# Performance work log

Hardware: AMD Instinct MI355X
Metric: run time of the kernel (lower is better)

## Reference

```python
import jax, jax.numpy as jnp
from jax import lax

D_MODEL = 4096
BATCH = 1
SEQ = 16384
DEPTH = 1

MIX_WIDTH = D_MODEL
POOL_WIDTH = D_MODEL // 4
POOL_WINDOWS = (2, 4, 8, 16)
POOL_GROUPS = len(POOL_WINDOWS)
POOL_GROUP_DIM = POOL_WIDTH // POOL_GROUPS
HEAD_DIM = 128
N_HEADS = (MIX_WIDTH - POOL_WIDTH) // HEAD_DIM
N_KV = 4
HPG = N_HEADS // N_KV
KV_WIDTH = N_KV * HEAD_DIM
ROT_DIM = HEAD_DIM // 4
ROPE_THETA = 500000.0
CMP_LEN = 32
CMP_STRIDE = 16
CMP_HIDDEN = 256
SLC_LEN = 64
SLC_TOPK = 16
WIN = 512
Q_BLOCK = 128
D_FF = 11008
CONV_W = 3
PLE_DIM = 256
EPS = 1e-6
NEG = -1e30
BIG = 1e9
OFF_Q = POOL_WIDTH
OFF_KV = OFF_Q + N_HEADS * HEAD_DIM
OFF_G = OFF_KV + 6 * KV_WIDTH
IN_WIDTH = OFF_G + 3 * N_HEADS


def rms_norm(x, w):
    xf = x.astype(jnp.float32)
    y = xf * lax.rsqrt(jnp.mean(xf * xf, axis=-1, keepdims=True) + EPS)
    return (y * w.astype(jnp.float32)).astype(x.dtype)


def rope_partial(x, pos):
    half = ROT_DIM // 2
    inv = ROPE_THETA ** (-jnp.arange(0, ROT_DIM, 2, dtype=jnp.float32) / ROT_DIM)
    ang = pos.astype(jnp.float32)[..., None] * inv
    cos = jnp.cos(ang)[:, :, None, :].astype(x.dtype)
    sin = jnp.sin(ang)[:, :, None, :].astype(x.dtype)
    x1 = x[..., :half]
    x2 = x[..., half:ROT_DIM]
    return jnp.concatenate([x1 * cos - x2 * sin, x2 * cos + x1 * sin, x[..., ROT_DIM:]], axis=-1)


def masked_softmax(s, mask):
    s = jnp.where(mask, s.astype(jnp.float32), NEG)
    return jax.nn.softmax(s, axis=-1) * mask.astype(jnp.float32)


def pool_mixer(u, w_pool, scale):
    B, S, _ = u.shape
    ug = u.reshape(B, S, POOL_GROUPS, POOL_GROUP_DIM).astype(jnp.float32)
    t1 = jnp.arange(1, S + 1, dtype=jnp.float32)
    outs = []
    for gi, w in enumerate(POOL_WINDOWS):
        ch = ug[:, :, gi]
        c = jnp.cumsum(ch, axis=1)
        prev = jnp.pad(c, ((0, 0), (w, 0), (0, 0)))[:, :S]
        cnt = jnp.minimum(t1, float(w))[None, :, None]
        outs.append((c - prev) / cnt - ch)
    m = jnp.stack(outs, axis=2).astype(u.dtype)
    y = jnp.einsum("bsgc,gcd->bsgd", m, w_pool).reshape(B, S, POOL_WIDTH)
    return y * scale


def compress_blocks(kv, pos_emb, w1, w2):
    B, S = kv.shape[:2]
    n_cmp = (S - CMP_LEN) // CMP_STRIDE + 1
    idx = jnp.arange(n_cmp)[:, None] * CMP_STRIDE + jnp.arange(CMP_LEN)[None, :]
    blocks = kv[:, idx] + pos_emb[None, None, :, None, :]
    blocks = blocks.transpose(0, 1, 3, 2, 4).reshape(B, n_cmp, N_KV, CMP_LEN * HEAD_DIM)
    return jax.nn.gelu(blocks @ w1) @ w2


def nsa_attention(q, k_cmp, v_cmp, k_slc, v_slc, k_win, v_win, gates):
    B, S = q.shape[:2]
    n_cmp = k_cmp.shape[1]
    n_slc = S // SLC_LEN
    topk = min(SLC_TOPK, n_slc)
    r = SLC_LEN // CMP_STRIDE
    c = CMP_LEN // CMP_STRIDE
    scale = HEAD_DIM ** -0.5
    cmp_end = jnp.arange(n_cmp) * CMP_STRIDE + CMP_LEN - 1
    kb = k_slc.reshape(B, n_slc, SLC_LEN, N_KV, HEAD_DIM).transpose(0, 3, 1, 2, 4)
    vb = v_slc.reshape(B, n_slc, SLC_LEN, N_KV, HEAD_DIM).transpose(0, 3, 1, 2, 4)
    kw = jnp.pad(k_win, ((0, 0), (WIN, 0), (0, 0), (0, 0)))
    vw = jnp.pad(v_win, ((0, 0), (WIN, 0), (0, 0), (0, 0)))
    bi = jnp.arange(B)[:, None, None, None]
    gi = jnp.arange(N_KV)[None, :, None, None]
    blk_ids = jnp.arange(n_slc)
    pad_imp = r * n_slc + 4 - n_cmp

    def block(qb):
        s0 = qb * Q_BLOCK
        t = s0 + jnp.arange(Q_BLOCK)
        qx = lax.dynamic_slice_in_dim(q, s0, Q_BLOCK, axis=1).reshape(B, Q_BLOCK, N_KV, HPG, HEAD_DIM)
        s_c = jnp.einsum("bqghd,bngd->bghqn", qx, k_cmp) * scale
        p_c = masked_softmax(s_c, cmp_end[None, :] <= t[:, None])
        o_c = jnp.einsum("bghqn,bngd->bqghd", p_c.astype(v_cmp.dtype), v_cmp)
        imp = jnp.pad(p_c.sum(axis=2), ((0, 0), (0, 0), (0, 0), (0, pad_imp)))
        imp_slc = jnp.zeros(imp.shape[:3] + (n_slc,), jnp.float32)
        for m in range(r):
            for n in range(c):
                o = m + n
                imp_slc = imp_slc + imp[..., o:o + r * n_slc:r]
        cur = (t // SLC_LEN)[:, None]
        jj = blk_ids[None, :]
        forced = (jj == 0) | (jj == cur) | (jj == cur - 1)
        sel = jnp.where(jj > cur, NEG, jnp.where(forced, BIG, imp_slc))
        _, idx = lax.top_k(sel, topk)
        ks = kb[bi, gi, idx].reshape(B, N_KV, Q_BLOCK, topk * SLC_LEN, HEAD_DIM)
        vs = vb[bi, gi, idx].reshape(B, N_KV, Q_BLOCK, topk * SLC_LEN, HEAD_DIM)
        kpos = (idx[..., None] * SLC_LEN + jnp.arange(SLC_LEN)).reshape(B, N_KV, 1, Q_BLOCK, topk * SLC_LEN)
        s_s = jnp.einsum("bqghd,bgqkd->bghqk", qx, ks) * scale
        p_s = masked_softmax(s_s, kpos <= t[None, None, None, :, None])
        o_s = jnp.einsum("bghqk,bgqkd->bqghd", p_s.astype(vs.dtype), vs)
        kband = lax.dynamic_slice_in_dim(kw, s0, WIN + Q_BLOCK, axis=1)
        vband = lax.dynamic_slice_in_dim(vw, s0, WIN + Q_BLOCK, axis=1)
        kp = s0 - WIN + jnp.arange(WIN + Q_BLOCK)
        m_w = (kp[None, :] <= t[:, None]) & (kp[None, :] > t[:, None] - WIN) & (kp[None, :] >= 0)
        s_w = jnp.einsum("bqghd,bkgd->bghqk", qx, kband) * scale
        p_w = masked_softmax(s_w, m_w)
        o_w = jnp.einsum("bghqk,bkgd->bqghd", p_w.astype(vband.dtype), vband)
        g = lax.dynamic_slice_in_dim(gates, s0, Q_BLOCK, axis=1)
        shp = (B, Q_BLOCK, N_HEADS, HEAD_DIM)
        out = (g[..., 0:1] * o_c.reshape(shp) + g[..., 1:2] * o_s.reshape(shp)
               + g[..., 2:3] * o_w.reshape(shp))
        return out.reshape(B, Q_BLOCK, N_HEADS * HEAD_DIM)

    out = lax.map(block, jnp.arange(S // Q_BLOCK))
    return out.transpose(1, 0, 2, 3).reshape(B, S, N_HEADS * HEAD_DIM)


def causal_dwconv(a, w, b):
    S = a.shape[1]
    ap = jnp.pad(a, ((0, 0), (CONV_W - 1, 0), (0, 0)))
    y = b
    for k in range(CONV_W):
        y = y + ap[:, k:k + S] * w[k]
    return y


def setup_inputs(seed: int = 0) -> dict:
    key = jax.random.key(seed)
    ks = jax.random.split(key, 32)

    def nrm(k, shape, s):
        return jax.random.normal(k, shape, jnp.float32) * s

    def gain(k, shape):
        return 1.0 + 0.02 * jax.random.normal(k, shape, jnp.float32)

    L = DEPTH
    return {
        "x": nrm(ks[0], (BATCH, SEQ, D_MODEL), 1.0),
        "p": nrm(ks[1], (DEPTH, BATCH, SEQ, PLE_DIM), 1.0),
        "positions": jnp.broadcast_to(jnp.arange(SEQ, dtype=jnp.int32)[None, :], (BATCH, SEQ)),
        "norm1_w": gain(ks[2], (L, D_MODEL)),
        "w_in": nrm(ks[3], (L, D_MODEL, IN_WIDTH), D_MODEL ** -0.5),
        "w_pool": nrm(ks[4], (L, POOL_GROUPS, POOL_GROUP_DIM, POOL_GROUP_DIM), POOL_GROUP_DIM ** -0.5),
        "pool_scale": gain(ks[5], (L, POOL_WIDTH)),
        "q_norm_w": gain(ks[6], (L, HEAD_DIM)),
        "k_norm_cmp_w": gain(ks[7], (L, HEAD_DIM)),
        "k_norm_slc_w": gain(ks[8], (L, HEAD_DIM)),
        "k_norm_win_w": gain(ks[9], (L, HEAD_DIM)),
        "cmp_pos_k": nrm(ks[10], (L, CMP_LEN, HEAD_DIM), 0.02),
        "cmp_pos_v": nrm(ks[11], (L, CMP_LEN, HEAD_DIM), 0.02),
        "cmp_k_w1": nrm(ks[12], (L, CMP_LEN * HEAD_DIM, CMP_HIDDEN), (CMP_LEN * HEAD_DIM) ** -0.5),
        "cmp_k_w2": nrm(ks[13], (L, CMP_HIDDEN, HEAD_DIM), CMP_HIDDEN ** -0.5),
        "cmp_v_w1": nrm(ks[14], (L, CMP_LEN * HEAD_DIM, CMP_HIDDEN), (CMP_LEN * HEAD_DIM) ** -0.5),
        "cmp_v_w2": nrm(ks[15], (L, CMP_HIDDEN, HEAD_DIM), CMP_HIDDEN ** -0.5),
        "w_o": nrm(ks[16], (L, MIX_WIDTH, D_MODEL), MIX_WIDTH ** -0.5),
        "norm2_w": gain(ks[17], (L, D_MODEL)),
        "w_ffn_in": nrm(ks[18], (L, D_MODEL, 2 * D_FF), D_MODEL ** -0.5),
        "conv_w": nrm(ks[19], (L, CONV_W, D_FF), CONV_W ** -0.5),
        "conv_b": nrm(ks[20], (L, D_FF), 0.01),
        "w_ffn_out": nrm(ks[21], (L, D_FF, D_MODEL), D_FF ** -0.5),
        "w_ple_proj": nrm(ks[22], (L, PLE_DIM, D_MODEL), PLE_DIM ** -0.5),
        "ple_norm_w": gain(ks[23], (L, D_MODEL)),
        "ple_gate_norm_w": gain(ks[24], (L, D_MODEL)),
        "w_ple_gate": nrm(ks[25], (L, D_MODEL, D_MODEL), D_MODEL ** -0.5),
    }


def reference(x, p, positions, norm1_w, w_in, w_pool, pool_scale, q_norm_w, k_norm_cmp_w, k_norm_slc_w,
              k_norm_win_w, cmp_pos_k, cmp_pos_v, cmp_k_w1, cmp_k_w2, cmp_v_w1, cmp_v_w2, w_o, norm2_w,
              w_ffn_in, conv_w, conv_b, w_ffn_out, w_ple_proj, ple_norm_w, ple_gate_norm_w, w_ple_gate):
    B, S, _ = x.shape
    n_cmp = (S - CMP_LEN) // CMP_STRIDE + 1
    cmp_end = jnp.arange(n_cmp) * CMP_STRIDE + CMP_LEN - 1
    pos_cmp = positions[:, cmp_end]
    h = x
    for i in range(DEPTH):
        xn = rms_norm(h, norm1_w[i])
        z = xn @ w_in[i]

        def kv(j):
            return z[..., OFF_KV + j * KV_WIDTH:OFF_KV + (j + 1) * KV_WIDTH].reshape(B, S, N_KV, HEAD_DIM)

        u = z[..., :POOL_WIDTH]
        q = z[..., OFF_Q:OFF_KV].reshape(B, S, N_HEADS, HEAD_DIM)
        q = rope_partial(rms_norm(q, q_norm_w[i]), positions)
        kc = compress_blocks(kv(0), cmp_pos_k[i], cmp_k_w1[i], cmp_k_w2[i])
        kc = rope_partial(rms_norm(kc, k_norm_cmp_w[i]), pos_cmp)
        vc = compress_blocks(kv(1), cmp_pos_v[i], cmp_v_w1[i], cmp_v_w2[i])
        k_s = rope_partial(rms_norm(kv(2), k_norm_slc_w[i]), positions)
        v_s = kv(3)
        k_w = rope_partial(rms_norm(kv(4), k_norm_win_w[i]), positions)
        v_w = kv(5)
        gates = jax.nn.sigmoid(z[..., OFF_G:].astype(jnp.float32)).astype(x.dtype).reshape(B, S, N_HEADS, 3)
        o_attn = nsa_attention(q, kc, vc, k_s, v_s, k_w, v_w, gates)
        o_pool = pool_mixer(u, w_pool[i], pool_scale[i])
        h = h + jnp.concatenate([o_pool, o_attn], axis=-1) @ w_o[i]
        hn = rms_norm(h, norm2_w[i])
        ab = hn @ w_ffn_in[i]
        a = causal_dwconv(ab[..., :D_FF], conv_w[i], conv_b[i])
        h = h + (jax.nn.silu(a) * ab[..., D_FF:]) @ w_ffn_out[i]
        e = rms_norm(p[i] @ w_ple_proj[i], ple_norm_w[i])
        g = jax.nn.sigmoid(rms_norm(h, ple_gate_norm_w[i]) @ w_ple_gate[i])
        h = h + e * g
    return h
```

## Files before the change

### kernel.hip

```cpp
#include <hip/hip_runtime.h>
#include <cstdio>
#include <cstdint>

#ifndef PROBE_DBL
#define PROBE_DBL 0
#endif
#define REP(k) _Pragma("unroll") for (int rep_ = 0; rep_ < 1 + ((PROBE_DBL >> (k)) & 1); ++rep_)
#ifndef MK_ONE_LAUNCH
#define MK_ONE_LAUNCH 1
#endif

#define LAS __attribute__((address_space(3)))
typedef unsigned short bf16_t;
typedef short bf16x8 __attribute__((ext_vector_type(8)));
typedef short s16x4 __attribute__((ext_vector_type(4)));
typedef float f32x2 __attribute__((ext_vector_type(2)));
typedef float f32x4 __attribute__((ext_vector_type(4)));
typedef float f32x16 __attribute__((ext_vector_type(16)));
typedef unsigned u32x2 __attribute__((ext_vector_type(2)));
typedef unsigned u32x4 __attribute__((ext_vector_type(4)));
typedef int i32x4 __attribute__((ext_vector_type(4)));
typedef int i32x8 __attribute__((ext_vector_type(8)));

constexpr int S_ = 16384, DM = 4096, INW = 7240, LDZ = 7424, POOLW = 1024, NH = 24, NKV = 4, HPG = 6, HD = 128;
constexpr int OFF_Q = 1024, OFF_KV = 4096, OFF_G = 7168, DFF = 11008, NFI = 22016, PLE = 256, NGATE = 72;
constexpr int ZROWS = S_ + 64, XNROWS = S_ + 256, CHUNK = 8192;
constexpr float EPS = 1e-6f;
constexpr float SM_C = 0.08838834764831845f * 1.4426950408889634f;
constexpr int NWAVES = 8, NTHREADS = 512;
constexpr float WG8_SCALE = 128.0f;

constexpr size_t al256(size_t x) { return (x + 255) / 256 * 256; }
constexpr size_t WS_CTL   = 0;
constexpr size_t CTL_BYTES = 262144;
constexpr size_t WS_SSQ1 = WS_CTL + 65536, WS_SSQ2 = WS_CTL + 131072, WS_SSQ3 = WS_CTL + 196608;
constexpr size_t WS_WIN   = WS_CTL + CTL_BYTES;
constexpr size_t WS_WO    = WS_WIN + al256((size_t)LDZ * DM * 2);
constexpr size_t WS_WFI   = WS_WO + al256((size_t)DM * DM * 2);
constexpr size_t WS_WFO   = WS_WFI + al256((size_t)NFI * DM * 2);
constexpr size_t WS_WG    = WS_WFO + al256((size_t)DM * DFF * 2);
constexpr size_t WS_WPLE  = WS_WG + al256((size_t)DM * DM * 2);
constexpr size_t WS_WPOOL = WS_WPLE + al256((size_t)DM * PLE * 2);
constexpr size_t WS_WC1K  = WS_WPOOL + al256((size_t)1024 * 256 * 2);
constexpr size_t WS_WC1V  = WS_WC1K + al256((size_t)256 * 4096 * 2);
constexpr size_t WS_COS   = WS_WC1V + al256((size_t)256 * 4096 * 2);
constexpr size_t WS_SIN   = WS_COS + al256((size_t)S_ * 16 * 4);
constexpr size_t WS_TAB   = WS_SIN + al256((size_t)S_ * 16 * 4);
constexpr size_t WS_XNP   = WS_TAB + 4096;
constexpr size_t WS_XN    = WS_XNP + (size_t)2 * DM * 2;
constexpr size_t WS_PB    = WS_XN + al256((size_t)XNROWS * DM * 2);
constexpr size_t WS_R     = WS_PB + al256((size_t)S_ * PLE * 2);
constexpr size_t WS_Z     = WS_R;
constexpr size_t WS_M     = WS_Z + al256((size_t)ZROWS * LDZ * 2);
constexpr size_t WS_G     = WS_M + al256((size_t)S_ * POOLW * 2);
constexpr size_t WS_H1    = WS_G + al256((size_t)S_ * NGATE * 4);
constexpr size_t WS_KC    = WS_H1 + al256((size_t)8192 * 256 * 4);
constexpr size_t WS_VC    = WS_KC + al256((size_t)4 * 1024 * 128 * 2);
constexpr size_t WS_L     = WS_VC + al256((size_t)4 * 1024 * 128 * 2);
constexpr size_t WS_OACC  = WS_L + al256((size_t)S_ * NH * 4);
constexpr size_t WS_IMPP  = WS_OACC + al256((size_t)S_ * 3072 * 4);
constexpr size_t WS_IMPF  = WS_IMPP + al256((size_t)S_ * 4 * 256 * 4);
constexpr size_t WS_BM    = WS_IMPF + al256((size_t)S_ * 4 * 256 * 4);
constexpr size_t WS_MIX   = WS_BM + al256((size_t)S_ * 4 * 8 * 4);
constexpr size_t WS_END_A = WS_MIX + al256((size_t)S_ * DM * 2);
constexpr size_t WS_ERAW  = WS_R;
constexpr size_t WS_ACT   = WS_ERAW + al256((size_t)S_ * DM * 2);
constexpr size_t WS_ERSTD = WS_ACT + al256((size_t)S_ * DFF * 2);
constexpr size_t WS_END_B = WS_ERSTD + al256((size_t)S_ * 4);
static_assert(WS_ERAW + (size_t)S_ * DM * 2 <= WS_Z + (size_t)ZROWS * LDZ * 2, "eraw must fit inside the dead z region while mix is still being read");
constexpr size_t WS_NEED  = WS_END_A > WS_END_B ? WS_END_A : WS_END_B;
static_assert(WS_MIX >= WS_END_B || true, "");

constexpr int LDS_STAGE = 131072;
constexpr int LDS_MISC  = LDS_STAGE;
constexpr int LDS_XCH   = LDS_STAGE + 64;
constexpr int LDS_BYTES = LDS_XCH + 4096;

__device__ __forceinline__ unsigned cvt_pk_bf16(float lo, float hi) { unsigned r; asm volatile("v_cvt_pk_bf16_f32 %0, %1, %2" : "=v"(r) : "v"(lo), "v"(hi)); return r; }
__device__ __forceinline__ float bf_lo(unsigned u) { return __uint_as_float(u << 16); }
__device__ __forceinline__ float bf_hi(unsigned u) { return __uint_as_float(u & 0xffff0000u); }
__device__ __forceinline__ float bf2f(bf16_t b) { return __uint_as_float(((unsigned)b) << 16); }
__device__ __forceinline__ float wave_sum(float v) {
#pragma unroll
    for (int o = 32; o >= 1; o >>= 1) v += __shfl_xor(v, o);
    return v;
}
__device__ __forceinline__ float wave_max(float v) {
#pragma unroll
    for (int o = 32; o >= 1; o >>= 1) v = fmaxf(v, __shfl_xor(v, o));
    return v;
}
__device__ __forceinline__ float sigmoidf_(float x) { return 1.0f / (1.0f + __expf(-x)); }

#define XB_TMO      128
#define XB_XCNT(j)  (256  + 64 * (j))
#define XB_XSUB(j)  (1280 + 64 * (j))
#define XB_XGEN(j)  (2304 + 64 * (j))
#define XB_TOP      3328
#define XB_TOPGEN   3392
#define XCD_BAR_WORDS 3456
#define XB_SPIN_CAP (1u << 18)
__device__ __forceinline__ unsigned xb_ld(unsigned* p)              { return __hip_atomic_load(p, __ATOMIC_RELAXED, __HIP_MEMORY_SCOPE_AGENT); }
__device__ __forceinline__ unsigned xb_add(unsigned* p, unsigned v) { return __hip_atomic_fetch_add(p, v, __ATOMIC_RELAXED, __HIP_MEMORY_SCOPE_AGENT); }
__device__ __forceinline__ unsigned xb_xcc_id() { return (unsigned)__builtin_amdgcn_s_getreg((3 << 11) | 20) & 0xFu; }
#define XB_SPIN(cond, bar) do { unsigned _sp = 0; while (cond) { __builtin_amdgcn_s_sleep(1); \
    if ((++_sp & 255u) == 0u) { if (xb_ld(&(bar)[XB_TMO])) break; if (_sp > XB_SPIN_CAP) { atomicAdd(&(bar)[XB_TMO], 1u); break; } } } } while (0)
struct XcdBarrier { unsigned* bar; unsigned x; volatile LAS unsigned* st; };
__device__ __forceinline__ XcdBarrier xcd_barrier_post(unsigned* bar, volatile LAS unsigned* st) {
    XcdBarrier b; b.bar = bar; b.x = xb_xcc_id(); b.st = st;
    if (threadIdx.x == 0) (void)xb_add(&bar[XB_XCNT(b.x)], 1u);
    return b;
}
__device__ __forceinline__ void xcd_barrier_complete(unsigned* bar, unsigned x, unsigned& nloc, unsigned& nx) {
    const unsigned G = gridDim.x * gridDim.y * gridDim.z;
    unsigned sum, cnt, mine, sp = 0u;
    for (;;) {
        sum = 0u; cnt = 0u; mine = 0u;
#pragma unroll
        for (unsigned j = 0; j < 16; ++j) { const unsigned c = xb_ld(&bar[XB_XCNT(j)]); sum += c; cnt += (c > 0u) ? 1u : 0u; mine = (j == x) ? c : mine; }
        if (sum == G) break;
        __builtin_amdgcn_s_sleep(1);
        if ((++sp & 255u) == 0u) { if (xb_ld(&bar[XB_TMO])) break; if (sp > XB_SPIN_CAP) { atomicAdd(&bar[XB_TMO], 1u); break; } }
    }
    nloc = mine > 0u ? mine : 1u; nx = cnt > 0u ? cnt : 1u;
// ... 34 lines not shown
    const float* conv_w; const float* conv_b; const float* w_ffn_out; const float* w_ple_proj; const float* ple_norm_w; const float* ple_gate_norm_w; const float* w_ple_gate;
    float* out; unsigned char* ws; int ph_lo, ph_hi;
};

namespace pg8 {
constexpr int BM = 256, BK = 64, HALF = 128, HTB = HALF * BK * 2, STAGE_BYTES = 8 * HTB, NXCD = 8, WGM = 8;
__host__ __device__ __forceinline__ int lds_byte(int r, int c) { const int st = (r >> 4) * 2 + (c >> 5), rr = r & 15, cc = c & 31, ob = rr * 64 + cc * 2; return st * 1024 + (ob ^ (((ob >> 9) & 1) << 5)); }
__host__ __device__ __forceinline__ void stage_rc(int b, int& R, int& C) { const int st = b / 1024, sb = b % 1024, swz = sb ^ (((sb >> 9) & 1) << 5); R = (st >> 1) * 16 + swz / 64; C = (st & 1) * 32 + (swz % 64) / 2; }
__host__ __device__ __forceinline__ int perm32(int rho) { const int n = rho >> 4, i = rho & 15; return 8 * (i >> 2) + 4 * n + (i & 3); }
struct Unit { int pm, pn; };

struct StaticOrder {
    int nM, nN, nwg, G, c;
    __device__ void init(int nM_, int nN_, int G_, int c_) { nM = nM_; nN = nN_; nwg = nM * nN; G = G_; c = c_; }
    __device__ bool next(int i, Unit& u) const {
        const long L = (long)i * G + c; if (L >= nwg) return false;
        int wgid = (int)L; { const int q = nwg / NXCD, r = nwg % NXCD, xcd = wgid % NXCD, off = wgid / NXCD; wgid = (xcd < r ? xcd * (q + 1) : r * (q + 1) + (xcd - r) * q) + off; }
        const int nig = WGM * nN, gid = wgid / nig, fm = gid * WGM, gsz = (nM - fm) < WGM ? (nM - fm) : WGM;
        u.pm = fm + ((wgid % nig) % gsz); u.pn = (wgid % nig) / gsz; return true;
    }
};

struct GStd {
    const char* A; const char* B; unsigned lda, ldb; int nt;
    __device__ __forceinline__ const char* a_base(const Unit& u) const { return A + (size_t)u.pm * 256 * lda * 2; }
    __device__ __forceinline__ const char* b_base(const Unit& u) const { return B + (size_t)u.pn * 256 * ldb * 2; }
    __device__ __forceinline__ size_t kpairA() const { return 256; }
};
struct GPool {
    const char* A; const char* B; unsigned lda, ldb; int nt;
    __device__ __forceinline__ const char* a_base(const Unit& u) const { return A + (size_t)u.pm * 256 * lda * 2 + (size_t)u.pn * 512; }
    __device__ __forceinline__ const char* b_base(const Unit& u) const { return B + (size_t)u.pn * 256 * ldb * 2; }
    __device__ __forceinline__ size_t kpairA() const { return 256; }
};
struct GCmp {
    const char* Z; const char* Bk; const char* Bv; unsigned lda, ldb; int nt;
    __device__ __forceinline__ const char* a_base(const Unit& u) const { const int which = u.pm >> 4, g = (u.pm >> 2) & 3, rt = u.pm & 3;
        return Z + (size_t)(OFF_KV + which * 512 + g * 128) * 2 + (size_t)rt * 256 * lda * 2; }
    __device__ __forceinline__ const char* b_base(const Unit& u) const { return (u.pm >> 4) ? Bv : Bk; }
    __device__ __forceinline__ size_t kpairA() const { return (size_t)LDZ * 2; }
};

struct EpiBf16 {
    static constexpr bool PERM = true;
    bf16_t* O; int ldc;
    __device__ __forceinline__ void operator()(const f32x4 (&acc)[2][2][4][2], const Unit& u, int wr, int wc, int fr, int fq) const {
        const int row0 = u.pm * BM + wr * 64 + fr, col0 = u.pn * BM + wc * 32 + 8 * fq;
#pragma unroll
        for (int ai = 0; ai < 2; ++ai)
#pragma unroll
            for (int m = 0; m < 4; ++m) { bf16_t* rowp = O + (size_t)(row0 + ai * HALF + m * 16) * ldc + col0;
#pragma unroll
                for (int bj = 0; bj < 2; ++bj) { const f32x4 v0 = acc[ai][bj][m][0], v1 = acc[ai][bj][m][1];
                    u32x4 w; w.x = cvt_pk_bf16(v0[0], v0[1]); w.y = cvt_pk_bf16(v0[2], v0[3]); w.z = cvt_pk_bf16(v1[0], v1[1]); w.w = cvt_pk_bf16(v1[2], v1[3]);
                    *(u32x4*)(rowp + bj * HALF) = w; } }
    }
};
struct EpiBf16Ssq {
    static constexpr bool PERM = true;
    bf16_t* O; int ldc; float* ssq;
    __device__ __forceinline__ void operator()(const f32x4 (&acc)[2][2][4][2], const Unit& u, int wr, int wc, int fr, int fq) const {
        const int row0 = u.pm * BM + wr * 64 + fr, col0 = u.pn * BM + wc * 32 + 8 * fq;
#pragma unroll
        for (int ai = 0; ai < 2; ++ai)
#pragma unroll
            for (int m = 0; m < 4; ++m) { const int row = row0 + ai * HALF + m * 16; bf16_t* rowp = O + (size_t)row * ldc + col0; float s = 0.f;
#pragma unroll
                for (int bj = 0; bj < 2; ++bj) { const f32x4 v0 = acc[ai][bj][m][0], v1 = acc[ai][bj][m][1];
                    s += v0[0] * v0[0] + v0[1] * v0[1] + v0[2] * v0[2] + v0[3] * v0[3] + v1[0] * v1[0] + v1[1] * v1[1] + v1[2] * v1[2] + v1[3] * v1[3];
                    u32x4 w; w.x = cvt_pk_bf16(v0[0], v0[1]); w.y = cvt_pk_bf16(v0[2], v0[3]); w.z = cvt_pk_bf16(v1[0], v1[1]); w.w = cvt_pk_bf16(v1[2], v1[3]);
                    *(u32x4*)(rowp + bj * HALF) = w; }
                s += __shfl_xor(s, 16); s += __shfl_xor(s, 32);
                if (fq == 0) unsafeAtomicAdd(ssq + row, s); }
    }
};
struct EpiBf16Scale {
    static constexpr bool PERM = true;
    bf16_t* O; int ldc; const float* colscale;
    __device__ __forceinline__ void operator()(const f32x4 (&acc)[2][2][4][2], const Unit& u, int wr, int wc, int fr, int fq) const {
        const int row0 = u.pm * BM + wr * 64 + fr, col0 = u.pn * BM + wc * 32 + 8 * fq;
#pragma unroll
        for (int bj = 0; bj < 2; ++bj) { const f32x4 s0 = *(const f32x4*)(colscale + col0 + bj * HALF), s1 = *(const f32x4*)(colscale + col0 + bj * HALF + 4);
#pragma unroll
            for (int ai = 0; ai < 2; ++ai)
#pragma unroll
                for (int m = 0; m < 4; ++m) { bf16_t* rowp = O + (size_t)(row0 + ai * HALF + m * 16) * ldc + col0;
                    const f32x4 v0 = acc[ai][bj][m][0] * s0, v1 = acc[ai][bj][m][1] * s1;
                    u32x4 w; w.x = cvt_pk_bf16(v0[0], v0[1]); w.y = cvt_pk_bf16(v0[2], v0[3]); w.z = cvt_pk_bf16(v1[0], v1[1]); w.w = cvt_pk_bf16(v1[2], v1[3]);
                    *(u32x4*)(rowp + bj * HALF) = w; } }
    }
};
struct EpiResF32 {
    static constexpr bool PERM = false;
    const float* base; float* C; int ldc; int row_off;
    __device__ __forceinline__ void operator()(const f32x4 (&acc)[2][2][4][2], const Unit& u, int wr, int wc, int fr, int fq) const {
        const int row0 = u.pm * BM + wr * 64 + fr + row_off, col0 = u.pn * BM + wc * 32 + 4 * fq;
#pragma unroll
        for (int ai = 0; ai < 2; ++ai)
#pragma unroll
            for (int m = 0; m < 4; ++m) { const size_t off = (size_t)(row0 + ai * HALF + m * 16) * ldc + col0;
#pragma unroll
                for (int bj = 0; bj < 2; ++bj)
#pragma unroll
                    for (int n = 0; n < 2; ++n) { const f32x4 b = *(const f32x4*)(base + off + bj * HALF + n * 16); *(f32x4*)(C + off + bj * HALF + n * 16) = b + acc[ai][bj][m][n]; }
                asm volatile("" ::: "memory"); }
    }
// ... 513 lines not shown
}
__device__ __forceinline__ void topk_task(const f32x4 pp, const f32x4 ff, unsigned* BM, int t, int g) {
    const int lane = threadIdx.x & 63;
    const int cur = t >> 6;
    unsigned nib = 0u;
    if (cur <= 15) { const int jb = lane * 4;
#pragma unroll
        for (int c = 0; c < 4; ++c) if (jb + c <= cur) nib |= 1u << c; }
    else {
        const int jb = lane * 4;
        unsigned key[4];
        {
            float fnext = __shfl_down(ff[0], 1);
            if (lane == 63) fnext = 0.f;
            const float v0 = pp[0] + ff[1], v1 = pp[1] + ff[2], v2 = pp[2] + ff[3], v3 = pp[3] + fnext;
            key[0] = (jb + 0 >= 1 && jb + 0 <= cur - 2) ? __float_as_uint(fmaxf(v0, 0.f)) + 1u : 0u;
            key[1] = (jb + 1 >= 1 && jb + 1 <= cur - 2) ? __float_as_uint(fmaxf(v1, 0.f)) + 1u : 0u;
            key[2] = (jb + 2 >= 1 && jb + 2 <= cur - 2) ? __float_as_uint(fmaxf(v2, 0.f)) + 1u : 0u;
            key[3] = (jb + 3 >= 1 && jb + 3 <= cur - 2) ? __float_as_uint(fmaxf(v3, 0.f)) + 1u : 0u;
        }
        unsigned prefix = 0u; bool exact = false;
        for (int b = 30; b >= 0; --b) {
            const unsigned trial = prefix | (1u << b);
            const int cnt = __popcll(__ballot(key[0] >= trial)) + __popcll(__ballot(key[1] >= trial)) + __popcll(__ballot(key[2] >= trial)) + __popcll(__ballot(key[3] >= trial));
            if (cnt >= 13) { prefix = trial; if (cnt == 13) { exact = true; break; } }
        }
#pragma unroll
        for (int c = 0; c < 4; ++c) if (exact ? (key[c] >= prefix) : (key[c] > prefix)) nib |= 1u << c;
        if (!exact) {
            int need = 13 - (__popcll(__ballot(key[0] > prefix)) + __popcll(__ballot(key[1] > prefix)) + __popcll(__ballot(key[2] > prefix)) + __popcll(__ballot(key[3] > prefix)));
            unsigned tie = 0u;
#pragma unroll
            for (int c = 0; c < 4; ++c) if (key[c] == prefix) tie |= 1u << c;
            for (int guard = 0; need > 0 && guard < 16; ++guard) {
                const unsigned long long any = __ballot(tie != 0u);
                if (any == 0ull) break;
                const int L = __builtin_ctzll(any);
                if (lane == L) { const unsigned low = tie & (0u - tie); nib |= low; tie ^= low; }
                --need;
            }
        }
        if (lane == 0) nib |= 1u;
        if (lane == (cur >> 2)) nib |= 1u << (cur & 3);
        if (lane == ((cur - 1) >> 2)) nib |= 1u << ((cur - 1) & 3);
    }
    unsigned x = nib << (4 * (lane & 7));
    x |= __shfl_xor(x, 1); x |= __shfl_xor(x, 2); x |= __shfl_xor(x, 4);
    if ((lane & 7) == 0) BM[((size_t)t * 4 + g) * 8 + (lane >> 3)] = x;
}
#undef KSWZ
}

template <bool FFN_REMAP = false>
__device__ __forceinline__ void convT(const float* __restrict__ src, int K, int N, bf16_t* __restrict__ dst, int ldd, LAS float* tile, int bid, int nb) {
    const int tid = threadIdx.x, tk = K >> 6, tn = (N + 63) >> 6, total = tk * tn;
    const int r = tid >> 4, c4 = (tid & 15) * 4;
    f32x4 v[2] = {{0.f, 0.f, 0.f, 0.f}, {0.f, 0.f, 0.f, 0.f}}, vn[2];
    if (bid < total) { const int nti = bid % tn, kti = bid / tn, ng = nti * 64 + c4;
#pragma unroll
        for (int h = 0; h < 2; ++h) if (ng < N) v[h] = *(const f32x4*)(src + (size_t)(kti * 64 + r + h * 32) * N + ng); }
    for (int idx = bid; idx < total; idx += nb) {
        const int nti = idx % tn, kti = idx / tn;
#pragma unroll
        for (int h = 0; h < 2; ++h) { LAS float* tp = tile + (r + h * 32) * 65 + c4; tp[0] = v[h][0]; tp[1] = v[h][1]; tp[2] = v[h][2]; tp[3] = v[h][3]; }
        {
            const int nx = idx + nb; vn[0] = (f32x4){0.f, 0.f, 0.f, 0.f}; vn[1] = vn[0];
            if (nx < total) { const int nti2 = nx % tn, kti2 = nx / tn, ng2 = nti2 * 64 + c4;
#pragma unroll
                for (int h = 0; h < 2; ++h) if (ng2 < N) vn[h] = *(const f32x4*)(src + (size_t)(kti2 * 64 + r + h * 32) * N + ng2); } }
        __syncthreads();
        const int n = tid >> 3, k8 = (tid & 7) * 8, ngl = nti * 64 + n;
        float e[8];
#pragma unroll
        for (int i = 0; i < 8; ++i) e[i] = tile[(k8 + i) * 65 + n];
        if (ngl < N) { u32x4 w; w.x = cvt_pk_bf16(e[0], e[1]); w.y = cvt_pk_bf16(e[2], e[3]); w.z = cvt_pk_bf16(e[4], e[5]); w.w = cvt_pk_bf16(e[6], e[7]);
            int drow = ngl; if (FFN_REMAP) { const int up = ngl >= DFF ? 1 : 0, f = ngl - up * DFF; drow = (f >> 7) * 256 + up * 128 + (f & 127); }
            *(u32x4*)(dst + (size_t)drow * ldd + kti * 64 + k8) = w; }
        __syncthreads();
        v[0] = vn[0]; v[1] = vn[1];
    }
}
__device__ __forceinline__ void convT8(const float* __restrict__ src, int K, int N, unsigned char* __restrict__ dst, int ldd, float scale, LAS float* tile, int bid, int nb) {
    const int tid = threadIdx.x, tk = K >> 6, tn = (N + 63) >> 6, total = tk * tn;
    const int r = tid >> 4, c4 = (tid & 15) * 4;
    f32x4 v[2] = {{0.f, 0.f, 0.f, 0.f}, {0.f, 0.f, 0.f, 0.f}}, vn[2];
    if (bid < total) { const int nti = bid % tn, kti = bid / tn, ng = nti * 64 + c4;
#pragma unroll
        for (int h = 0; h < 2; ++h) if (ng < N) v[h] = *(const f32x4*)(src + (size_t)(kti * 64 + r + h * 32) * N + ng); }
    for (int idx = bid; idx < total; idx += nb) {
        const int nti = idx % tn, kti = idx / tn;
#pragma unroll
        for (int h = 0; h < 2; ++h) { LAS float* tp = tile + (r + h * 32) * 65 + c4; tp[0] = v[h][0]; tp[1] = v[h][1]; tp[2] = v[h][2]; tp[3] = v[h][3]; }
        { const int nx = idx + nb; vn[0] = (f32x4){0.f, 0.f, 0.f, 0.f}; vn[1] = vn[0];
            if (nx < total) { const int nti2 = nx % tn, kti2 = nx / tn, ng2 = nti2 * 64 + c4;
#pragma unroll
                for (int h = 0; h < 2; ++h) if (ng2 < N) vn[h] = *(const f32x4*)(src + (size_t)(kti2 * 64 + r + h * 32) * N + ng2); } }
        __syncthreads();
        const int n = tid >> 3, k8 = (tid & 7) * 8, ngl = nti * 64 + n;
        float e[8];
#pragma unroll
        for (int i = 0; i < 8; ++i) e[i] = tile[(k8 + i) * 65 + n] * scale;
        if (ngl < N) { int p0 = __builtin_amdgcn_cvt_pk_fp8_f32(e[0], e[1], 0, false); p0 = __builtin_amdgcn_cvt_pk_fp8_f32(e[2], e[3], p0, true);
            int p1 = __builtin_amdgcn_cvt_pk_fp8_f32(e[4], e[5], 0, false); p1 = __builtin_amdgcn_cvt_pk_fp8_f32(e[6], e[7], p1, true);
            *(u32x2*)(dst + (size_t)ngl * ldd + kti * 64 + k8) = (u32x2){(unsigned)p0, (unsigned)p1}; }
        __syncthreads();
        v[0] = vn[0]; v[1] = vn[1];
    }
}
__device__ __forceinline__ void rmsnorm_rows(const float* __restrict__ src, const float* __restrict__ w, bf16_t* __restrict__ dst, int rows, int gw, int nw) {
    const int lane = threadIdx.x & 63;
    f32x4 v[16], vn[16];
    if (gw < rows) { const f32x4* sp = (const f32x4*)(src + (size_t)gw * DM);
#pragma unroll
        for (int i = 0; i < 16; ++i) v[i] = sp[lane + 64 * i]; }
    for (int row = gw; row < rows; row += nw) {
        const int nr = row + nw < rows ? row + nw : row;
        { const f32x4* sp = (const f32x4*)(src + (size_t)nr * DM);
#pragma unroll
          for (int i = 0; i < 16; ++i) vn[i] = sp[lane + 64 * i]; }
        float ss = 0.f;
#pragma unroll
        for (int i = 0; i < 16; ++i) ss += v[i][0] * v[i][0] + v[i][1] * v[i][1] + v[i][2] * v[i][2] + v[i][3] * v[i][3];
        ss = wave_sum(ss);
        const float rstd = rsqrtf(ss * (1.0f / DM) + EPS);
#pragma unroll
        for (int i = 0; i < 16; ++i) { const f32x4 ww = ((const f32x4*)w)[lane + 64 * i];
            u32x2 o; o.x = cvt_pk_bf16(v[i][0] * rstd * ww[0], v[i][1] * rstd * ww[1]); o.y = cvt_pk_bf16(v[i][2] * rstd * ww[2], v[i][3] * rstd * ww[3]);
            *(u32x2*)(dst + (size_t)row * DM + (lane + 64 * i) * 4) = o; }
#pragma unroll
        for (int i = 0; i < 16; ++i) v[i] = vn[i];
    }
}

struct Ptrs {
    bf16_t *Win, *Wo, *Wfi, *Wfo, *Wg, *Wple, *Wpool, *Wc1k, *Wc1v, *XN, *PB, *Z, *M, *KC, *VC, *MIX, *ACT, *ERAW;
    float *COS, *SIN, *TAB, *G, *H1, *L, *OACC, *IMPP, *IMPF, *ERSTD; unsigned* BM;
};

__device__ __forceinline__ void phase_prologue(const Params& P, const Ptrs& W, LAS unsigned char* lds) {
    const int bid = blockIdx.x, nb = gridDim.x, tid = threadIdx.x, lane = tid & 63, wv = tid >> 6;
    const int gw = bid * NWAVES + wv, nw = nb * NWAVES; const size_t gt = (size_t)bid * NTHREADS + tid, ntot = (size_t)nb * NTHREADS;
    LAS float* tile = (LAS float*)lds;
    rmsnorm_rows(P.x, P.norm1_w, W.XN, S_, gw, nw);
    convT(P.w_in, DM, INW, W.Win, DM, tile, bid, nb);
    for (size_t i = gt; i < (size_t)(LDZ - INW) * DM / 8; i += ntot) *(u32x4*)(W.Win + (size_t)INW * DM + i * 8) = (u32x4){0u, 0u, 0u, 0u};
    convT(P.w_o, DM, DM, W.Wo, DM, tile, bid, nb);
    convT<true>(P.w_ffn_in, DM, NFI, W.Wfi, DM, tile, bid, nb);
    for (size_t i = gt; i < (size_t)2 * DM / 8; i += ntot) *(u32x4*)(W.XN - 2 * DM + i * 8) = (u32x4){0u, 0u, 0u, 0u};
    convT(P.w_ffn_out, DFF, DM, W.Wfo, DFF, tile, bid, nb);
    convT8(P.w_ple_gate, DM, DM, (unsigned char*)W.Wg, DM, WG8_SCALE, tile, bid, nb);
    convT(P.w_ple_proj, PLE, DM, W.Wple, PLE, tile, bid, nb);
    for (int g = 0; g < 4; ++g) convT(P.w_pool + (size_t)g * 65536, 256, 256, W.Wpool + (size_t)g * 65536, 256, tile, bid, nb);
    convT(P.cmp_k_w1, 4096, 256, W.Wc1k, 4096, tile, bid, nb);
    convT(P.cmp_v_w1, 4096, 256, W.Wc1v, 4096, tile, bid, nb);
    for (size_t i = gt; i < (size_t)S_ * PLE / 8; i += ntot) { const f32x4 a = *(const f32x4*)(P.p + i * 8), b = *(const f32x4*)(P.p + i * 8 + 4);
        u32x4 w; w.x = cvt_pk_bf16(a[0], a[1]); w.y = cvt_pk_bf16(a[2], a[3]); w.z = cvt_pk_bf16(b[0], b[1]); w.w = cvt_pk_bf16(b[2], b[3]); *(u32x4*)(W.PB + i * 8) = w; }
    for (size_t i = gt; i < (size_t)S_ * 16; i += ntot) { const int t = (int)(i >> 4), fi = (int)(i & 15);
        const float inv = exp2f(-(float)fi * (18.931568569324174f / 16.0f)); const float ang = (float)P.positions[t] * inv;
        const double ad = (double)ang; const double kk = rint(ad * 0.15915494309189535); const float rf = (float)(ad - kk * 6.283185307179586);
        W.COS[i] = __cosf(rf); W.SIN[i] = __sinf(rf); }
    for (int o = gw; o < 512; o += nw) { const int which = o >> 8, j = o & 255; const float* pe = which ? P.cmp_pos_v : P.cmp_pos_k; const float* w1 = which ? P.cmp_v_w1 : P.cmp_k_w1;
        float s = 0.f; for (int r = lane; r < 4096; r += 64) s += pe[r] * w1[(size_t)r * 256 + j];
        s = wave_sum(s); if (lane == 0) W.TAB[o] = s; }
    if (gw == 0) { float mq = fmaxf(fabsf(P.q_norm_w[lane]), fabsf(P.q_norm_w[lane + 64])); mq = wave_max(mq);
        float mc = wave_max(fmaxf(fabsf(P.k_norm_cmp_w[lane]), fabsf(P.k_norm_cmp_w[lane + 64])));
        float ms = wave_max(fmaxf(fabsf(P.k_norm_slc_w[lane]), fabsf(P.k_norm_slc_w[lane + 64])));
        float mw = wave_max(fmaxf(fabsf(P.k_norm_win_w[lane]), fabsf(P.k_norm_win_w[lane + 64])));
        const float c = 11.313708498984761f * 1.4426950408889634f * mq * 1.01f;
        if (lane == 0) { W.TAB[512] = c * mc; W.TAB[513] = c * ms; W.TAB[514] = c * mw; } }
}

__device__ __forceinline__ void phase_postz(const Params& P, const Ptrs& W, int gw, int nw) {
    const int tid = threadIdx.x, lane = tid & 63;
    const f32x2 wq = *(const f32x2*)(P.q_norm_w + 2 * lane), wks = *(const f32x2*)(P.k_norm_slc_w + 2 * lane), wkw = *(const f32x2*)(P.k_norm_win_w + 2 * lane);
    for (int t = gw; t < S_; t += nw) {
        bf16_t* zr = W.Z + (size_t)t * LDZ;
        float cs0 = 0.f, cs1 = 0.f, sn0 = 0.f, sn1 = 0.f;
        if (lane < 16) { const int i0 = (2 * lane) & 15; cs0 = W.COS[t * 16 + i0]; cs1 = W.COS[t * 16 + i0 + 1]; sn0 = W.SIN[t * 16 + i0]; sn1 = W.SIN[t * 16 + i0 + 1]; }
        unsigned uv[32];
#pragma unroll
        for (int v = 0; v < 32; ++v) { const int col = v < 24 ? OFF_Q + v * HD : (v < 28 ? OFF_KV + 2 * 512 + (v - 24) * HD : OFF_KV + 4 * 512 + (v - 28) * HD);
            uv[v] = *((const unsigned*)(zr + col) + lane); }
#pragma unroll
        for (int v = 0; v < 32; ++v) {
            const f32x2 ww = v < 24 ? wq : (v < 28 ? wks : wkw);
            const unsigned u = uv[v]; const float x0 = bf_lo(u), x1 = bf_hi(u);
            const float ss = wave_sum(x0 * x0 + x1 * x1);
            const float rstd = rsqrtf(ss * (1.0f / HD) + EPS);
            float y0 = x0 * rstd * ww[0], y1 = x1 * rstd * ww[1];
            const float p0 = __shfl_xor(y0, 8), p1 = __shfl_xor(y1, 8);
            if (lane < 8) { y0 = y0 * cs0 - p0 * sn0; y1 = y1 * cs1 - p1 * sn1; }
            else if (lane < 16) { y0 = y0 * cs0 + p0 * sn0; y1 = y1 * cs1 + p1 * sn1; }
            uv[v] = cvt_pk_bf16(y0, y1);
        }
        {
            const int gi = lane >> 4, wlen = 2 << gi, c0 = lane * 16; const int cnt = (t + 1) < wlen ? (t + 1) : wlen;
            float s[16];
// ... 59 lines not shown
            ss += e0 * e0 + e1 * e1 + e2 * e2 + e3 * e3 + e4 * e4 + e5 * e5 + e6 * e6 + e7 * e7; }
        ss = wave_sum(ss);
        if (lane == 0) W.ERSTD[row] = rsqrtf(ss * (1.0f / DM) + EPS);
#pragma unroll
        for (int i = 0; i < 8; ++i) a[i] = an[i];
    }
}

constexpr int N_PHASES = 11;
__device__ __forceinline__ Params kargs() {
#if defined(__HIP_DEVICE_COMPILE__)
    unsigned long long p = (unsigned long long)__builtin_amdgcn_kernarg_segment_ptr();
    asm volatile("" : "+s"(p));
    return *(const __attribute__((address_space(4))) Params*)p;
#else
    return Params{};
#endif
}
__device__ __forceinline__ Ptrs mkptrs(unsigned char* ws) {
    Ptrs W;
    W.Win = (bf16_t*)(ws + WS_WIN); W.Wo = (bf16_t*)(ws + WS_WO); W.Wfi = (bf16_t*)(ws + WS_WFI); W.Wfo = (bf16_t*)(ws + WS_WFO); W.Wg = (bf16_t*)(ws + WS_WG);
    W.Wple = (bf16_t*)(ws + WS_WPLE); W.Wpool = (bf16_t*)(ws + WS_WPOOL); W.Wc1k = (bf16_t*)(ws + WS_WC1K); W.Wc1v = (bf16_t*)(ws + WS_WC1V);
    W.XN = (bf16_t*)(ws + WS_XN); W.PB = (bf16_t*)(ws + WS_PB); W.Z = (bf16_t*)(ws + WS_Z); W.M = (bf16_t*)(ws + WS_M); W.KC = (bf16_t*)(ws + WS_KC); W.VC = (bf16_t*)(ws + WS_VC);
    W.MIX = (bf16_t*)(ws + WS_MIX); W.ACT = (bf16_t*)(ws + WS_ACT); W.ERAW = (bf16_t*)(ws + WS_ERAW);
    W.COS = (float*)(ws + WS_COS); W.SIN = (float*)(ws + WS_SIN); W.TAB = (float*)(ws + WS_TAB); W.G = (float*)(ws + WS_G); W.H1 = (float*)(ws + WS_H1); W.L = (float*)(ws + WS_L);
    W.OACC = (float*)(ws + WS_OACC); W.IMPP = (float*)(ws + WS_IMPP); W.IMPF = (float*)(ws + WS_IMPF); W.ERSTD = (float*)(ws + WS_ERSTD); W.BM = (unsigned*)(ws + WS_BM);
    return W;
}
__global__ void __launch_bounds__(NTHREADS, 2) fwd(Params Punused) {
    extern __shared__ __attribute__((aligned(16))) unsigned char lds_raw[];
    LAS unsigned char* lds = (LAS unsigned char*)lds_raw;
    const int tid = threadIdx.x;
    const int G = gridDim.x, bid = blockIdx.x;
    const int gw = bid * NWAVES + (tid >> 6), nw = G * NWAVES;

    if (tid < 16) ((LAS unsigned*)(lds + LDS_MISC))[tid] = 0u;
    __syncthreads();
    int lo, hi; XcdBarrier bar;
    { const Params P = kargs(); lo = P.ph_lo; hi = P.ph_hi;
      bar.bar = (unsigned*)(P.ws + WS_CTL); bar.x = 0; bar.st = (volatile LAS unsigned*)(lds + LDS_MISC);
      if (hi - lo > 1) bar = xcd_barrier_post((unsigned*)(P.ws + WS_CTL), (volatile LAS unsigned*)(lds + LDS_MISC)); }
#ifdef PH_MASK
#define IN(k) (((PH_MASK >> (k)) & 1) && lo <= (k) && (k) < hi)
#else
#define IN(k) (lo <= (k) && (k) < hi)
#endif
#define SEAM(k) do { if (IN(k) && IN((k) + 1)) xcd_barrier(bar); } while (0)
#define PHASE_VARS const Params P = kargs(); const Ptrs W = mkptrs(P.ws); (void)W;
#define ATT_ARGS att::AttnArgs AA{W.Z, W.KC, W.VC, W.G, W.L, W.OACC, W.MIX, W.BM, W.TAB};

    if (IN(0)) { PHASE_VARS REP(0) { phase_prologue(P, W, lds); } SEAM(0); }
    if (IN(1)) {
        PHASE_VARS
        pg8::GStd g{(const char*)W.XN, (const char*)W.Win, DM, DM, DM / 64}; pg8::StaticOrder S; S.init(S_ / 256, OFF_G / 256, G, bid);
        pg8::EpiBf16 E{W.Z, LDZ};
        REP(1) { pg8::gemm_phase(lds, g, S, E); } SEAM(1);
    }
    if (IN(2)) {
        PHASE_VARS
        if (G > 64) {
            if (bid < 32) { pg8::GCmp g{(const char*)W.Z, (const char*)W.Wc1k, (const char*)W.Wc1v, 16 * LDZ, 4096, 64}; pg8::StaticOrder S; S.init(32, 1, 32, bid);
                pg8::EpiCmpGelu E{W.H1, W.TAB}; pg8::gemm_phase(lds, g, S, E); }
            else if (bid < 96) {
                pg8::GStd g{(const char*)W.XN, (const char*)(W.Win + (size_t)OFF_G * DM), DM, DM, DM / 64}; pg8::StaticOrder S; S.init(S_ / 256, 1, 64, bid - 32);
                pg8::EpiBf16 E{W.Z + OFF_G, LDZ}; pg8::gemm_phase(lds, g, S, E); }
            else phase_postz(P, W, (bid - 96) * NWAVES + (tid >> 6), (G - 96) * NWAVES);
        } else {
            { pg8::GStd g{(const char*)W.XN, (const char*)(W.Win + (size_t)OFF_G * DM), DM, DM, DM / 64}; pg8::StaticOrder S; S.init(S_ / 256, 1, G, bid);
              pg8::EpiBf16 E{W.Z + OFF_G, LDZ}; pg8::gemm_phase(lds, g, S, E); }
            { pg8::GCmp g{(const char*)W.Z, (const char*)W.Wc1k, (const char*)W.Wc1v, 16 * LDZ, 4096, 64}; pg8::StaticOrder S; S.init(32, 1, G, bid);
              pg8::EpiCmpGelu E{W.H1, W.TAB}; pg8::gemm_phase(lds, g, S, E); }
            phase_postz(P, W, gw, nw);
        }
        SEAM(2);
    }
    if (IN(3)) {
        PHASE_VARS
        for (size_t i = (size_t)bid * NTHREADS + tid; i < (size_t)S_ * NGATE; i += (size_t)G * NTHREADS) { const int t = (int)(i / NGATE), c = (int)(i % NGATE); W.G[i] = sigmoidf_(bf2f(W.Z[(size_t)t * LDZ + OFF_G + c])); }
        phase_cmpfin(P, W);
        { pg8::GPool g{(const char*)W.M, (const char*)W.Wpool, POOLW, 256, 4}; pg8::StaticOrder S; S.init(S_ / 256, 4, G, bid);
          pg8::EpiBf16Scale E{W.MIX, DM, P.pool_scale}; pg8::gemm_phase(lds, g, S, E); }
        SEAM(3);
    }
    if (IN(4)) {
        PHASE_VARS ATT_ARGS
        REP(4)
        for (int base = 0, rnd = 0; base < 1536; base += G, ++rnd) {
            int qt, g, hp;
            if (G == 256) { const int x = bid & 7, r = bid >> 3, qp = (rnd / 3) ? 63 - r : r; if (rnd >= 6) break; g = x & 3; qt = 2 * qp + (x >> 2); hp = rnd % 3; }
            else { const int Lu = base + ((rnd & 1) ? G - 1 - bid : bid); if (Lu >= 1536) continue; qt = Lu / 12; const int rem = Lu % 12; g = rem / 3; hp = rem % 3; }
            att::attn_unit<att::MODE_CMP>(AA, (LAS char*)lds, qt, g, hp);
            asm volatile("s_waitcnt vmcnt(0)" ::: "memory");
            att::attn_unit<att::MODE_WIN>(AA, (LAS char*)lds, qt, g, hp); }
        SEAM(4);
    }
    if (IN(5)) {
        PHASE_VARS ATT_ARGS
        for (int k = gw, r = 0; k < 4096; k += nw, ++r) { const int hiT = (r + 1) * nw < 4096 ? (r + 1) * nw : 4096;
            const int task = (r & 1) ? hiT - 1 - (k - r * nw) : k;
            att::imp_task(AA, W.IMPP, W.IMPF, task >> 2, task & 3);
            asm volatile("s_waitcnt vmcnt(0)" ::: "memory");
            { const int tb = (task >> 2) * 16, gg = task & 3; f32x4 pp, ff, pn, fn;
              att::topk_load(W.IMPP, W.IMPF, tb, gg, pp, ff);
              for (int q = 0; q < 16; ++q) { att::topk_load(W.IMPP, W.IMPF, tb + (q < 15 ? q + 1 : q), gg, pn, fn); att::topk_task(pp, ff, W.BM, tb + q, gg); pp = pn; ff = fn; } } }
        SEAM(5);
    }
    if (IN(6)) {
        PHASE_VARS ATT_ARGS
        REP(6)
// ... 68 lines not shown
```

Before: 7.741 ms.

## Run attention Q/KV columns of input projection as FP8 GEMM

Splits the main input projection so pool columns and gate columns keep bf16 while the Q and K/V columns (1024..OFF_G) use an FP8 GEMM path. The prologue now also writes an FP8 copy of the normalized input and an FP8 transposed, scaled copy of those weight columns, and a new epilogue rescales the accumulator before bf16 store. This aims to cut MFMA time and operand bandwidth on the largest slice of the projection, at the cost of reduced precision for queries and keys/values plus extra workspace and prologue conversion work.

```diff
diff --git a/kernel.hip b/kernel.hip
--- a/kernel.hip
+++ b/kernel.hip
@@ -49,7 +49,9 @@
 constexpr size_t WS_XNP   = WS_TAB + 4096;
 constexpr size_t WS_XN    = WS_XNP + (size_t)2 * DM * 2;
 constexpr size_t WS_PB    = WS_XN + al256((size_t)XNROWS * DM * 2);
-constexpr size_t WS_R     = WS_PB + al256((size_t)S_ * PLE * 2);
+constexpr size_t WS_XN8   = WS_PB + al256((size_t)S_ * PLE * 2);
+constexpr size_t WS_WIN8  = WS_XN8 + al256((size_t)S_ * DM);
+constexpr size_t WS_R     = WS_WIN8 + al256((size_t)(OFF_G - POOLW) * DM);
 constexpr size_t WS_Z     = WS_R;
 constexpr size_t WS_M     = WS_Z + al256((size_t)ZROWS * LDZ * 2);
 constexpr size_t WS_G     = WS_M + al256((size_t)S_ * POOLW * 2);
@@ -69,7 +71,7 @@
 constexpr size_t WS_END_B = WS_ERSTD + al256((size_t)S_ * 4);
 static_assert(WS_ERAW + (size_t)S_ * DM * 2 <= WS_Z + (size_t)ZROWS * LDZ * 2, "eraw must fit inside the dead z region while mix is still being read");
 constexpr size_t WS_NEED  = WS_END_A > WS_END_B ? WS_END_A : WS_END_B;
-static_assert(WS_MIX >= WS_END_B || true, "");
+static_assert(WS_NEED <= (size_t)1440000000, "workspace map exceeds the guaranteed 4 x largest-tensor bytes");
 
 constexpr int LDS_STAGE = 131072;
 constexpr int LDS_MISC  = LDS_STAGE;
@@ -210,6 +212,21 @@
             for (int m = 0; m < 4; ++m) { bf16_t* rowp = O + (size_t)(row0 + ai * HALF + m * 16) * ldc + col0;
 #pragma unroll
                 for (int bj = 0; bj < 2; ++bj) { const f32x4 v0 = acc[ai][bj][m][0], v1 = acc[ai][bj][m][1];
+                    u32x4 w; w.x = cvt_pk_bf16(v0[0], v0[1]); w.y = cvt_pk_bf16(v0[2], v0[3]); w.z = cvt_pk_bf16(v1[0], v1[1]); w.w = cvt_pk_bf16(v1[2], v1[3]);
+                    *(u32x4*)(rowp + bj * HALF) = w; } }
+    }
+};
+struct EpiBf16S {
+    static constexpr bool PERM = true;
+    bf16_t* O; int ldc; float s;
+    __device__ __forceinline__ void operator()(const f32x4 (&acc)[2][2][4][2], const Unit& u, int wr, int wc, int fr, int fq) const {
+        const int row0 = u.pm * BM + wr * 64 + fr, col0 = u.pn * BM + wc * 32 + 8 * fq;
+#pragma unroll
+        for (int ai = 0; ai < 2; ++ai)
+#pragma unroll
+            for (int m = 0; m < 4; ++m) { bf16_t* rowp = O + (size_t)(row0 + ai * HALF + m * 16) * ldc + col0;
+#pragma unroll
+                for (int bj = 0; bj < 2; ++bj) { const f32x4 v0 = acc[ai][bj][m][0] * s, v1 = acc[ai][bj][m][1] * s;
                     u32x4 w; w.x = cvt_pk_bf16(v0[0], v0[1]); w.y = cvt_pk_bf16(v0[2], v0[3]); w.z = cvt_pk_bf16(v1[0], v1[1]); w.w = cvt_pk_bf16(v1[2], v1[3]);
                     *(u32x4*)(rowp + bj * HALF) = w; } }
     }
@@ -829,13 +846,14 @@
 }
 
 template <bool FFN_REMAP = false>
-__device__ __forceinline__ void convT(const float* __restrict__ src, int K, int N, bf16_t* __restrict__ dst, int ldd, LAS float* tile, int bid, int nb) {
+__device__ __forceinline__ void convT(const float* __restrict__ src0, int K, int N, bf16_t* __restrict__ dst, int ldd, LAS float* tile, int bid, int nb, int Nfull = 0, int n0 = 0) {
+    const float* __restrict__ src = src0 + n0; if (Nfull == 0) Nfull = N;
     const int tid = threadIdx.x, tk = K >> 6, tn = (N + 63) >> 6, total = tk * tn;
     const int r = tid >> 4, c4 = (tid & 15) * 4;
     f32x4 v[2] = {{0.f, 0.f, 0.f, 0.f}, {0.f, 0.f, 0.f, 0.f}}, vn[2];
     if (bid < total) { const int nti = bid % tn, kti = bid / tn, ng = nti * 64 + c4;
 #pragma unroll
-        for (int h = 0; h < 2; ++h) if (ng < N) v[h] = *(const f32x4*)(src + (size_t)(kti * 64 + r + h * 32) * N + ng); }
+        for (int h = 0; h < 2; ++h) if (ng < N) v[h] = *(const f32x4*)(src + (size_t)(kti * 64 + r + h * 32) * Nfull + ng); }
     for (int idx = bid; idx < total; idx += nb) {
         const int nti = idx % tn, kti = idx / tn;
 #pragma unroll
@@ -844,7 +862,7 @@
             const int nx = idx + nb; vn[0] = (f32x4){0.f, 0.f, 0.f, 0.f}; vn[1] = vn[0];
             if (nx < total) { const int nti2 = nx % tn, kti2 = nx / tn, ng2 = nti2 * 64 + c4;
 #pragma unroll
-                for (int h = 0; h < 2; ++h) if (ng2 < N) vn[h] = *(const f32x4*)(src + (size_t)(kti2 * 64 + r + h * 32) * N + ng2); } }
+                for (int h = 0; h < 2; ++h) if (ng2 < N) vn[h] = *(const f32x4*)(src + (size_t)(kti2 * 64 + r + h * 32) * Nfull + ng2); } }
         __syncthreads();
         const int n = tid >> 3, k8 = (tid & 7) * 8, ngl = nti * 64 + n;
         float e[8];
@@ -857,13 +875,14 @@
         v[0] = vn[0]; v[1] = vn[1];
     }
 }
-__device__ __forceinline__ void convT8(const float* __restrict__ src, int K, int N, unsigned char* __restrict__ dst, int ldd, float scale, LAS float* tile, int bid, int nb) {
+__device__ __forceinline__ void convT8(const float* __restrict__ src0, int K, int N, unsigned char* __restrict__ dst, int ldd, float scale, LAS float* tile, int bid, int nb, int Nfull = 0, int n0 = 0) {
+    const float* __restrict__ src = src0 + n0; if (Nfull == 0) Nfull = N;
     const int tid = threadIdx.x, tk = K >> 6, tn = (N + 63) >> 6, total = tk * tn;
     const int r = tid >> 4, c4 = (tid & 15) * 4;
     f32x4 v[2] = {{0.f, 0.f, 0.f, 0.f}, {0.f, 0.f, 0.f, 0.f}}, vn[2];
     if (bid < total) { const int nti = bid % tn, kti = bid / tn, ng = nti * 64 + c4;
 #pragma unroll
-        for (int h = 0; h < 2; ++h) if (ng < N) v[h] = *(const f32x4*)(src + (size_t)(kti * 64 + r + h * 32) * N + ng); }
+        for (int h = 0; h < 2; ++h) if (ng < N) v[h] = *(const f32x4*)(src + (size_t)(kti * 64 + r + h * 32) * Nfull + ng); }
     for (int idx = bid; idx < total; idx += nb) {
         const int nti = idx % tn, kti = idx / tn;
 #pragma unroll
@@ -871,7 +890,7 @@
         { const int nx = idx + nb; vn[0] = (f32x4){0.f, 0.f, 0.f, 0.f}; vn[1] = vn[0];
             if (nx < total) { const int nti2 = nx % tn, kti2 = nx / tn, ng2 = nti2 * 64 + c4;
 #pragma unroll
-                for (int h = 0; h < 2; ++h) if (ng2 < N) vn[h] = *(const f32x4*)(src + (size_t)(kti2 * 64 + r + h * 32) * N + ng2); } }
+                for (int h = 0; h < 2; ++h) if (ng2 < N) vn[h] = *(const f32x4*)(src + (size_t)(kti2 * 64 + r + h * 32) * Nfull + ng2); } }
         __syncthreads();
         const int n = tid >> 3, k8 = (tid & 7) * 8, ngl = nti * 64 + n;
         float e[8];
@@ -884,7 +903,7 @@
         v[0] = vn[0]; v[1] = vn[1];
     }
 }
-__device__ __forceinline__ void rmsnorm_rows(const float* __restrict__ src, const float* __restrict__ w, bf16_t* __restrict__ dst, int rows, int gw, int nw) {
+__device__ __forceinline__ void rmsnorm_rows(const float* __restrict__ src, const float* __restrict__ w, bf16_t* __restrict__ dst, int rows, int gw, int nw, unsigned char* __restrict__ dst8 = nullptr) {
     const int lane = threadIdx.x & 63;
     f32x4 v[16], vn[16];
     if (gw < rows) { const f32x4* sp = (const f32x4*)(src + (size_t)gw * DM);
@@ -903,7 +922,9 @@
 #pragma unroll
         for (int i = 0; i < 16; ++i) { const f32x4 ww = ((const f32x4*)w)[lane + 64 * i];
             u32x2 o; o.x = cvt_pk_bf16(v[i][0] * rstd * ww[0], v[i][1] * rstd * ww[1]); o.y = cvt_pk_bf16(v[i][2] * rstd * ww[2], v[i][3] * rstd * ww[3]);
-            *(u32x2*)(dst + (size_t)row * DM + (lane + 64 * i) * 4) = o; }
+            *(u32x2*)(dst + (size_t)row * DM + (lane + 64 * i) * 4) = o;
+            if (dst8) { int pk = __builtin_amdgcn_cvt_pk_fp8_f32(v[i][0] * rstd * ww[0], v[i][1] * rstd * ww[1], 0, false); pk = __builtin_amdgcn_cvt_pk_fp8_f32(v[i][2] * rstd * ww[2], v[i][3] * rstd * ww[3], pk, true);
+                *(int*)(dst8 + (size_t)row * DM + (lane + 64 * i) * 4) = pk; } }
 #pragma unroll
         for (int i = 0; i < 16; ++i) v[i] = vn[i];
     }
@@ -918,8 +939,10 @@
     const int bid = blockIdx.x, nb = gridDim.x, tid = threadIdx.x, lane = tid & 63, wv = tid >> 6;
     const int gw = bid * NWAVES + wv, nw = nb * NWAVES; const size_t gt = (size_t)bid * NTHREADS + tid, ntot = (size_t)nb * NTHREADS;
     LAS float* tile = (LAS float*)lds;
-    rmsnorm_rows(P.x, P.norm1_w, W.XN, S_, gw, nw);
-    convT(P.w_in, DM, INW, W.Win, DM, tile, bid, nb);
+    rmsnorm_rows(P.x, P.norm1_w, W.XN, S_, gw, nw, P.ws + WS_XN8);
+    convT(P.w_in, DM, POOLW, W.Win, DM, tile, bid, nb, INW, 0);
+    convT(P.w_in, DM, INW - OFF_G, W.Win + (size_t)OFF_G * DM, DM, tile, bid, nb, INW, OFF_G);
+    convT8(P.w_in, DM, OFF_G - POOLW, P.ws + WS_WIN8, DM, WG8_SCALE, tile, bid, nb, INW, POOLW);
     for (size_t i = gt; i < (size_t)(LDZ - INW) * DM / 8; i += ntot) *(u32x4*)(W.Win + (size_t)INW * DM + i * 8) = (u32x4){0u, 0u, 0u, 0u};
     convT(P.w_o, DM, DM, W.Wo, DM, tile, bid, nb);
     convT<true>(P.w_ffn_in, DM, NFI, W.Wfi, DM, tile, bid, nb);
@@ -1085,9 +1108,11 @@
     if (IN(0)) { PHASE_VARS REP(0) { phase_prologue(P, W, lds); } SEAM(0); }
     if (IN(1)) {
         PHASE_VARS
-        pg8::GStd g{(const char*)W.XN, (const char*)W.Win, DM, DM, DM / 64}; pg8::StaticOrder S; S.init(S_ / 256, OFF_G / 256, G, bid);
-        pg8::EpiBf16 E{W.Z, LDZ};
-        REP(1) { pg8::gemm_phase(lds, g, S, E); } SEAM(1);
+        { pg8::GStd g{(const char*)W.XN, (const char*)W.Win, DM, DM, DM / 64}; pg8::StaticOrder S; S.init(S_ / 256, POOLW / 256, G, bid);
+          pg8::EpiBf16 E{W.Z, LDZ}; pg8::gemm_phase(lds, g, S, E); }
+        { pg8::GStd g{(const char*)(P.ws + WS_XN8), (const char*)(P.ws + WS_WIN8), DM / 2, DM / 2, DM / 128}; pg8::StaticOrder S; S.init(S_ / 256, (OFF_G - POOLW) / 256, G, bid);
+          pg8::EpiBf16S E{W.Z + POOLW, LDZ, 1.0f / WG8_SCALE}; pg8::gemm_phase<pg8::GStd, pg8::EpiBf16S, true>(lds, g, S, E); }
+        SEAM(1);
     }
     if (IN(2)) {
         PHASE_VARS
```

Result: faster. 7.454 ms (-3.7%).
